# Performance work log

Measured on AMD Instinct MI355X. Metric: run time of the kernel, lower is better.

Reference implementation:

```python
"""Hybrid streaming encoder: one inference step of DEPTH layers for two request groups sharing the same weights.

Per layer (pre-RMSNorm, plain residual adds):
  h  = RMSNorm(x)
  [u | v_g | q | k | v | g] = h @ w_in                      (one combined input projection)
  A  = gMLP chunked spatial gating: gelu(u) * (W_s * LN(gelu(v_g)) + b_s), 128-position chunks,
       8 channel groups, W_s masked block-lower-triangular at CHUNK=64 granularity (chunk-causal)
  B  = sliding-window GQA (16 q heads, 4 kv heads, window 128 rounded to whole chunks) with ALiBi
       distance penalty and learned per-head attention sinks, in banded 64-query blocks
  x  = x + w_o( sigmoid(g_A) * (A @ w_pa) + sigmoid(g_B) * (B @ w_pb) )
  x  = x + w_down( gelu(causal_dwconv3(h2 @ w_up_gate)) * (h2 @ w_up_val) ),  h2 = RMSNorm(x)
y = RMSNorm_final(x)

Inputs:
  x_prompt   (BATCH, SEQ, D_MODEL)        first SEQ frames of new streams, positions 0..SEQ-1
  x_sample   (DEC_BATCH, DEC_SEQ, D_MODEL) next frames, positions PAST_LEN..PAST_LEN+DEC_SEQ-1
  cache_k    (DEPTH, DEC_BATCH, min(WINDOW, PAST_LEN), N_KV_HEADS, HEAD_DIM)  newest window K rows
  cache_v    (DEPTH, DEC_BATCH, min(WINDOW, PAST_LEN), N_KV_HEADS, HEAD_DIM)  newest window V rows
  cache_conv (DEPTH, DEC_BATCH, CONV_W - 1, D_FF)  last up-projected gate rows of the ConvFFN
  then the weights.
Returns the tuple:
  y_prompt          (BATCH, SEQ, D_MODEL)
  y_sample          (DEC_BATCH, DEC_SEQ, D_MODEL)
  new_k_prompt      (DEPTH, BATCH, min(WINDOW, SEQ), N_KV_HEADS, HEAD_DIM)
  new_v_prompt      (DEPTH, BATCH, min(WINDOW, SEQ), N_KV_HEADS, HEAD_DIM)
  new_conv_prompt   (DEPTH, BATCH, CONV_W - 1, D_FF)
  new_k_sample      (DEPTH, DEC_BATCH, DEC_SEQ, N_KV_HEADS, HEAD_DIM)
  new_v_sample      (DEPTH, DEC_BATCH, DEC_SEQ, N_KV_HEADS, HEAD_DIM)
  new_conv_sample   (DEPTH, DEC_BATCH, CONV_W - 1, D_FF)
  new_gmlp_v_sample (DEPTH, DEC_BATCH, DEC_SEQ, GMLP_WIDTH)  normalised v rows of the new gMLP chunk
"""
import jax, jax.numpy as jnp
from jax import lax

D_MODEL = 1024
BATCH = 16
SEQ = 4096
DEPTH = 1
DEC_BATCH = 32
DEC_SEQ = 64
PAST_LEN = 2048

CHUNK = 64
GMLP_CHUNK = 128
GMLP_WIDTH = 1024
GMLP_GROUPS = 8
GMLP_GROUP_DIM = GMLP_WIDTH // GMLP_GROUPS
N_HEADS = 16
N_KV_HEADS = 4
GQA_GROUP = N_HEADS // N_KV_HEADS
HEAD_DIM = 64
ATTN_WIDTH = N_HEADS * HEAD_DIM
KV_WIDTH = N_KV_HEADS * HEAD_DIM
WINDOW = 128
WIN_CHUNKS = WINDOW // CHUNK
D_FF = 2816
CONV_W = 3
EPS = 1e-6
NEG_INF = -1e30
SPLITS = [GMLP_WIDTH, 2 * GMLP_WIDTH, 2 * GMLP_WIDTH + ATTN_WIDTH,
          2 * GMLP_WIDTH + ATTN_WIDTH + KV_WIDTH, 2 * GMLP_WIDTH + ATTN_WIDTH + 2 * KV_WIDTH]
IN_COLS = 2 * GMLP_WIDTH + ATTN_WIDTH + 2 * KV_WIDTH + 2 * D_MODEL


def rms_norm(x, g):
    xf = x.astype(jnp.float32)
    y = xf * lax.rsqrt(jnp.mean(xf * xf, axis=-1, keepdims=True) + EPS)
    return (y * g.astype(jnp.float32)).astype(x.dtype)


def layer_norm(x, g, b):
    xf = x.astype(jnp.float32)
    mu = jnp.mean(xf, axis=-1, keepdims=True)
    xc = xf - mu
    y = xc * lax.rsqrt(jnp.mean(xc * xc, axis=-1, keepdims=True) + EPS)
    return (y * g.astype(jnp.float32) + b.astype(jnp.float32)).astype(x.dtype)


def alibi_slopes():
    return jnp.exp2(-8.0 * jnp.arange(1, N_HEADS + 1, dtype=jnp.float32) / N_HEADS)


def gmlp_spatial(u, vn, w_s, b_s):
    B, S, _ = u.shape
    L = min(S, GMLP_CHUNK)
    nc = S // L
    idx = jnp.arange(L)
    mask = (idx[None, :] // CHUNK) <= (idx[:, None] // CHUNK)
    w = w_s[:, :L, :L] * mask[None].astype(w_s.dtype)
    vg = vn.reshape(B, nc, L, GMLP_GROUPS, GMLP_GROUP_DIM)
    s = jnp.einsum('gts,bnsgc->bntgc', w, vg) + b_s[:, :L].T[None, None, :, :, None]
    return u * s.reshape(B, S, GMLP_WIDTH)


def sink_attend(qc, kb, vb, dist, valid, sinks):
    s = jnp.einsum('bnqhgd,bnshd->bnhgqs', qc, kb).astype(jnp.float32) * (HEAD_DIM ** -0.5)
    slopes = alibi_slopes().reshape(N_KV_HEADS, GQA_GROUP, 1, 1)
    s = jnp.where(valid, s - slopes * dist.astype(jnp.float32), NEG_INF)
    sink = sinks.astype(jnp.float32).reshape(N_KV_HEADS, GQA_GROUP, 1, 1)
    m = jnp.maximum(jnp.max(s, axis=-1, keepdims=True), sink)
    e = jnp.exp(s - m)
    p = e / (jnp.sum(e, axis=-1, keepdims=True) + jnp.exp(sink - m))
    return jnp.einsum('bnhgqs,bnshd->bnqhgd', p.astype(vb.dtype), vb)


def swa_prompt(q, k, v, sinks):
    B, S = q.shape[0], q.shape[1]
    nc = S // CHUNK
    nb = WIN_CHUNKS + 1
    pad = ((0, 0), (WINDOW, 0), (0, 0), (0, 0))
    kc = jnp.pad(k, pad).reshape(B, nc + WIN_CHUNKS, CHUNK, N_KV_HEADS, HEAD_DIM)
    vc = jnp.pad(v, pad).reshape(B, nc + WIN_CHUNKS, CHUNK, N_KV_HEADS, HEAD_DIM)
    kb = jnp.concatenate([kc[:, i:i + nc] for i in range(nb)], axis=2)
    vb = jnp.concatenate([vc[:, i:i + nc] for i in range(nb)], axis=2)
    qc = q.reshape(B, nc, CHUNK, N_KV_HEADS, GQA_GROUP, HEAD_DIM)
    qi = jnp.arange(CHUNK)
    kj = jnp.arange(nb * CHUNK)
    dist = jnp.abs(qi[:, None] + WINDOW - kj[None, :])
    kpos = jnp.arange(nc)[:, None] * CHUNK - WINDOW + kj[None, :]
    valid = (kpos >= 0)[None, :, None, None, None, :]
    o = sink_attend(qc, kb, vb, dist, valid, sinks)
    return o.reshape(B, S, ATTN_WIDTH)


def swa_sample(q, k, v, cache_k, cache_v, sinks):
    B, n = q.shape[0], q.shape[1]
    w = cache_k.shape[1]
    kb = jnp.concatenate([cache_k, k], axis=1)[:, None]
    vb = jnp.concatenate([cache_v, v], axis=1)[:, None]
    qc = q.reshape(B, 1, n, N_KV_HEADS, GQA_GROUP, HEAD_DIM)
    dist = jnp.abs(jnp.arange(n)[:, None] + w - jnp.arange(w + n)[None, :])
    valid = jnp.ones((w + n,), dtype=bool)
    o = sink_attend(qc, kb, vb, dist, valid, sinks)
    return o.reshape(B, n, ATTN_WIDTH)


def conv_ffn(h, w_up, w_conv, b_conv, w_down, conv_state):
    B, S, _ = h.shape
    up = h @ w_up
    a, val = jnp.split(up, 2, axis=-1)
    hist = jnp.zeros((B, CONV_W - 1, D_FF), a.dtype) if conv_state is None else conv_state
    a_ext = jnp.concatenate([hist, a], axis=1)
    c = b_conv + sum(w_conv[i] * a_ext[:, i:i + S] for i in range(CONV_W))
    out = (jax.nn.gelu(c) * val) @ w_down
    return out, a_ext[:, -(CONV_W - 1):]


def trunk(x, params, caches):
    (ln_mix_g, w_in, ln_v_g, ln_v_b, w_s, b_s, attn_sinks, w_pa, w_pb, w_o,
     ln_ffn_g, w_up, w_conv, b_conv, w_down, ln_final_g) = params
    B, S, _ = x.shape
    new_k, new_v, new_conv, new_gv = [], [], [], []
    for l in range(DEPTH):
        h = rms_norm(x, ln_mix_g[l])
        proj = h @ w_in[l]
        u, vg, q, k, v, gates = jnp.split(proj, SPLITS, axis=-1)
        vn = layer_norm(jax.nn.gelu(vg), ln_v_g[l], ln_v_b[l])
        a_out = gmlp_spatial(jax.nn.gelu(u), vn, w_s[l], b_s[l])
        q = q.reshape(B, S, N_HEADS, HEAD_DIM)
        k = k.reshape(B, S, N_KV_HEADS, HEAD_DIM)
        v = v.reshape(B, S, N_KV_HEADS, HEAD_DIM)
        if caches is None:
            b_out = swa_prompt(q, k, v, attn_sinks[l])
            keep = min(WINDOW, S)
            new_k.append(k[:, S - keep:])
            new_v.append(v[:, S - keep:])
            conv_state = None
        else:
            b_out = swa_sample(q, k, v, caches[0][l], caches[1][l], attn_sinks[l])
            new_k.append(k)
            new_v.append(v)
            new_gv.append(vn)
            conv_state = caches[2][l]
        gate_a, gate_b = jnp.split(jax.nn.sigmoid(gates), 2, axis=-1)
        merged = gate_a * (a_out @ w_pa[l]) + gate_b * (b_out @ w_pb[l])
        x = x + merged @ w_o[l]
        f, conv_new = conv_ffn(rms_norm(x, ln_ffn_g[l]), w_up[l], w_conv[l], b_conv[l], w_down[l], conv_state)
        new_conv.append(conv_new)
        x = x + f
    y = rms_norm(x, ln_final_g)
    gv = jnp.stack(new_gv) if caches is not None else None
    return y, jnp.stack(new_k), jnp.stack(new_v), jnp.stack(new_conv), gv


def setup_inputs(seed: int = 0) -> dict:
    key = jax.random.key(seed)
    ks = jax.random.split(key, 24)
    f32 = jnp.float32
    rows = min(WINDOW, PAST_LEN)
    nrm = lambda k, shape, s: jax.random.normal(k, shape, f32) * s
    return {
        'x_prompt': nrm(ks[0], (BATCH, SEQ, D_MODEL), 1.0),
        'x_sample': nrm(ks[1], (DEC_BATCH, DEC_SEQ, D_MODEL), 1.0),
        'cache_k': nrm(ks[2], (DEPTH, DEC_BATCH, rows, N_KV_HEADS, HEAD_DIM), 1.0),
        'cache_v': nrm(ks[3], (DEPTH, DEC_BATCH, rows, N_KV_HEADS, HEAD_DIM), 1.0),
        'cache_conv': nrm(ks[4], (DEPTH, DEC_BATCH, CONV_W - 1, D_FF), 1.0),
        'ln_mix_g': 1.0 + nrm(ks[5], (DEPTH, D_MODEL), 0.02),
        'w_in': nrm(ks[6], (DEPTH, D_MODEL, IN_COLS), D_MODEL ** -0.5),
        'ln_v_g': 1.0 + nrm(ks[7], (DEPTH, GMLP_WIDTH), 0.02),
        'ln_v_b': nrm(ks[8], (DEPTH, GMLP_WIDTH), 0.02),
        'w_s': nrm(ks[9], (DEPTH, GMLP_GROUPS, GMLP_CHUNK, GMLP_CHUNK), GMLP_CHUNK ** -0.5),
        'b_s': 1.0 + nrm(ks[10], (DEPTH, GMLP_GROUPS, GMLP_CHUNK), 0.1),
        'attn_sinks': nrm(ks[11], (DEPTH, N_HEADS), 0.5),
        'w_pa': nrm(ks[12], (DEPTH, GMLP_WIDTH, D_MODEL), GMLP_WIDTH ** -0.5),
        'w_pb': nrm(ks[13], (DEPTH, ATTN_WIDTH, D_MODEL), ATTN_WIDTH ** -0.5),
        'w_o': nrm(ks[14], (DEPTH, D_MODEL, D_MODEL), D_MODEL ** -0.5),
        'ln_ffn_g': 1.0 + nrm(ks[15], (DEPTH, D_MODEL), 0.02),
        'w_up': nrm(ks[16], (DEPTH, D_MODEL, 2 * D_FF), D_MODEL ** -0.5),
        'w_conv': nrm(ks[17], (DEPTH, CONV_W, D_FF), CONV_W ** -0.5),
        'b_conv': nrm(ks[18], (DEPTH, D_FF), 0.02),
        'w_down': nrm(ks[19], (DEPTH, D_FF, D_MODEL), D_FF ** -0.5),
        'ln_final_g': 1.0 + nrm(ks[20], (D_MODEL,), 0.02),
    }


def reference(x_prompt, x_sample, cache_k, cache_v, cache_conv, ln_mix_g, w_in, ln_v_g, ln_v_b,
              w_s, b_s, attn_sinks, w_pa, w_pb, w_o, ln_ffn_g, w_up, w_conv, b_conv, w_down, ln_final_g):
    params = (ln_mix_g, w_in, ln_v_g, ln_v_b, w_s, b_s, attn_sinks, w_pa, w_pb, w_o,
              ln_ffn_g, w_up, w_conv, b_conv, w_down, ln_final_g)
    y_prompt, new_k_prompt, new_v_prompt, new_conv_prompt, _ = trunk(x_prompt, params, None)
    y_sample, new_k_sample, new_v_sample, new_conv_sample, new_gmlp_v_sample = trunk(
        x_sample, params, (cache_k, cache_v, cache_conv))
    return (y_prompt, y_sample, new_k_prompt, new_v_prompt, new_conv_prompt,
            new_k_sample, new_v_sample, new_conv_sample, new_gmlp_v_sample)
```

## Files before the change

kernel.hip:

```cpp
#include <hip/hip_runtime.h>
#include <hip/hip_cooperative_groups.h>
#include <cstdio>
#include <cstdint>
namespace cg = cooperative_groups;

#ifndef MK_ONE_LAUNCH
#define MK_ONE_LAUNCH 1
#endif

#define LAS3 __attribute__((address_space(3)))
typedef unsigned short bf16_t;
typedef short bf16x8 __attribute__((ext_vector_type(8)));
typedef short s16x4 __attribute__((ext_vector_type(4)));
typedef float f32x4 __attribute__((ext_vector_type(4)));
typedef float f32x16 __attribute__((ext_vector_type(16)));
typedef unsigned u32x4 __attribute__((ext_vector_type(4)));
typedef unsigned u32x2 __attribute__((ext_vector_type(2)));

constexpr int DM = 1024, MP = 65536, MS = 2048, M = MP + MS, SEQ = 4096, NIN = 5632, DFF = 2816;
constexpr float EPS = 1e-6f;
constexpr size_t O_Y = 0, O_NKP = (size_t)M * DM, O_NVP = O_NKP + 524288, O_NCP = O_NVP + 524288, O_NKS = O_NCP + 90112, O_NVS = O_NKS + 524288,
                 O_NCS = O_NVS + 524288, O_NGV = O_NCS + 180224, O_END = O_NGV + 2097152;
constexpr size_t MiB = 1u << 20;
constexpr size_t WS_WIN = 1 * MiB, WS_WUP = 12 * MiB, WS_WDN = 23 * MiB, WS_WPA = 29 * MiB, WS_WPB = 31 * MiB, WS_WO = 33 * MiB;
// ... 168 lines not shown
                        for (int j = 0; j < 4; ++j) { v0[j] = gelu_t(v0[j]); v1[j] = gelu_t(v1[j]); } }
                    else if (act == 2) {
#pragma unroll
                        for (int j = 0; j < 4; ++j) { v0[j] = sigm(v0[j]); v1[j] = sigm(v1[j]); } }
                    else if (act == 3) { v0 = v0 * 0.125f; v1 = v1 * 0.125f; }
#pragma unroll
                    for (int j = 0; j < 4; ++j) { s += v0[j] + v1[j]; q += v0[j] * v0[j] + v1[j] * v1[j]; }
                    u32x4 w; w.x = cvt_pk_bf16(v0[0], v0[1]); w.y = cvt_pk_bf16(v0[2], v0[3]); w.z = cvt_pk_bf16(v1[0], v1[1]); w.w = cvt_pk_bf16(v1[2], v1[3]);
                    *(u32x4*)(rowp + bj * HALF) = w; }
                if (sidx >= 0) { s += __shfl_xor(s, 16); s += __shfl_xor(s, 32); q += __shfl_xor(q, 16); q += __shfl_xor(q, 32);
                    if (fq == 0) { float* sp = P.STATS + ((size_t)(row0 + ai * HALF + m * 16) * 16 + sidx) * 2; sp[0] = s; sp[1] = q; } }
                asm volatile("" ::: "memory"); }
        if (pn == 12 || pn == 13) {
            const bool smp = u.pm >= 256; const int j16 = u.pm & 15;
            if (smp || j16 == 15) {
                float* ob = P.out + (smp ? (pn == 12 ? O_NKS : O_NVS) : (pn == 12 ? O_NKP : O_NVP));
#pragma unroll
                for (int ai = 0; ai < 2; ++ai) { if (!smp && ai == 0) continue;
#pragma unroll
                    for (int m = 0; m < 4; ++m) { const int rl = wr * 64 + m * 16 + fr;
                        const size_t orow = smp ? (size_t)((u.pm - 256) * BM + ai * HALF + rl) : (size_t)((u.pm >> 4) * 128 + rl);
#pragma unroll
                        for (int bj = 0; bj < 2; ++bj)
#pragma unroll
                            for (int n = 0; n < 2; ++n) *(f32x4*)(ob + orow * 256 + bj * HALF + wc * 32 + 8 * fq + 4 * n) = acc[ai][bj][m][n];
                        asm volatile("" ::: "memory"); } }
            }
        }
    }
};

struct Epi3 {
    Ptrs P;
    __device__ __forceinline__ bool keep(const Unit& u) const { return u.part == 0; }
    __device__ __forceinline__ void operator()(Acc& acc, const Unit& u, int wr, int wc, int fr, int fq, LAS3 unsigned char*) const {
        asm volatile("" : "+v"(fr), "+v"(fq));
        const int row0 = u.pm * BM + wr * 64 + fr, col0 = u.pn * BM + wc * 32 + 8 * fq;
#pragma unroll
        for (int ai = 0; ai < 2; ++ai)
#pragma unroll
            for (int m = 0; m < 4; ++m) { const size_t off = (size_t)(row0 + ai * HALF + m * 16) * DM + col0;
#pragma unroll
                for (int bj = 0; bj < 2; ++bj) {
                    const u32x4 gb = *(const u32x4*)(P.GB + off + bj * HALF);
                    float b[8] = {bf_lo(gb.x), bf_hi(gb.x), bf_lo(gb.y), bf_hi(gb.y), bf_lo(gb.z), bf_hi(gb.z), bf_lo(gb.w), bf_hi(gb.w)};
#pragma unroll
                    for (int e = 0; e < 8; ++e) b[e] = fmaxf(b[e], 1e-30f);
                    if (u.part == 0) {
                        const u32x4 ga = *(const u32x4*)(P.GA + off + bj * HALF);
                        const float a[8] = {bf_lo(ga.x), bf_hi(ga.x), bf_lo(ga.y), bf_hi(ga.y), bf_lo(ga.z), bf_hi(ga.z), bf_lo(ga.w), bf_hi(ga.w)};
#pragma unroll
                        for (int e = 0; e < 8; ++e) acc[ai][bj][m][e >> 2][e & 3] *= a[e] / b[e];
                    } else {
                        float v[8];
#pragma unroll
                        for (int e = 0; e < 8; ++e) v[e] = acc[ai][bj][m][e >> 2][e & 3] * b[e];
                        u32x4 w; w.x = cvt_pk_bf16(v[0], v[1]); w.y = cvt_pk_bf16(v[2], v[3]); w.z = cvt_pk_bf16(v[4], v[5]); w.w = cvt_pk_bf16(v[6], v[7]);
                        *(u32x4*)(P.MG + off + bj * HALF) = w;
                    } } }
    }
};

struct Epi4 {
    Ptrs P;
    __device__ __forceinline__ bool keep(const Unit&) const { return false; }
    __device__ __forceinline__ void operator()(Acc& acc, const Unit& u, int wr, int wc, int fr, int fq, LAS3 unsigned char*) const {
        asm volatile("" : "+v"(fr), "+v"(fq));
        const int row0 = u.pm * BM + wr * 64 + fr, col0 = u.pn * BM + wc * 32 + 8 * fq;
        const float* xb = u.pm < 256 ? P.xp : P.xs - (size_t)MP * DM;
#pragma unroll
        for (int ai = 0; ai < 2; ++ai)
#pragma unroll
            for (int m = 0; m < 4; ++m) { const int row = row0 + ai * HALF + m * 16; const size_t off = (size_t)row * DM + col0; float q = 0.f;
#pragma unroll
                for (int bj = 0; bj < 2; ++bj) {
                    f32x4 v0 = *(const f32x4*)(xb + off + bj * HALF) + acc[ai][bj][m][0], v1 = *(const f32x4*)(xb + off + bj * HALF + 4) + acc[ai][bj][m][1];
                    *(f32x4*)(P.out + off + bj * HALF) = v0; *(f32x4*)(P.out + off + bj * HALF + 4) = v1;
                    q += (v0[0] * v0[0] + v0[1] * v0[1]) + (v0[2] * v0[2] + v0[3] * v0[3]) + (v1[0] * v1[0] + v1[1] * v1[1]) + (v1[2] * v1[2] + v1[3] * v1[3]);
                    u32x4 w; w.x = cvt_pk_bf16(v0[0], v0[1]); w.y = cvt_pk_bf16(v0[2], v0[3]); w.z = cvt_pk_bf16(v1[0], v1[1]); w.w = cvt_pk_bf16(v1[2], v1[3]);
                    *(u32x4*)(P.H + off + bj * HALF) = w; }
                q += __shfl_xor(q, 16); q += __shfl_xor(q, 32);
                if (fq == 0) P.SS1[(size_t)row * 16 + u.pn * 4 + wc] = q; }
    }
};

struct Epi5 {
    Ptrs P;
    __device__ __forceinline__ bool keep(const Unit&) const { return false; }
    __device__ __forceinline__ void operator()(const Acc& acc, const Unit& u, int wr, int wc, int fr, int fq, LAS3 unsigned char* lds) const {
        asm volatile("" : "+v"(fr), "+v"(fq));
        const int cc = wc * 32 + 8 * fq, col = u.pn * 128 + cc;
        const bool smp = u.pm >= 256; const int j16 = u.pm & 15;
        LAS3 float* bnd = (LAS3 float*)(lds + BND_OFF);
        LAS3 float* rsb = (LAS3 float*)(lds + BND_OFF + 4096) + 8;
        LAS3 float* cw = (LAS3 float*)(lds + BND_OFF + 5376);
        { const int t = threadIdx.x;
          if (t < 256) { const f32x4* sp = (const f32x4*)(P.SS1 + (size_t)(u.pm * BM + t) * 16); const f32x4 s = (sp[0] + sp[1]) + (sp[2] + sp[3]);
              rsb[t] = 1.0f / sqrtf(((s[0] + s[1]) + (s[2] + s[3])) * (1.0f / DM) + EPS); }
          const int k = t >> 7, c = t & 127; cw[t] = k < 3 ? P.w_conv[k * DFF + u.pn * 128 + c] : P.b_conv[u.pn * 128 + c]; }
        asm volatile("s_waitcnt lgkmcnt(0)" ::: "memory"); __builtin_amdgcn_s_barrier(); asm volatile("" ::: "memory");
        if (fr >= 14) {
#pragma unroll
            for (int ai = 0; ai < 2; ++ai) { const int rb = 2 * ai + wr; const float rsm = rsb[rb * 64 + 48 + fr];
#pragma unroll
                for (int n = 0; n < 2; ++n) { const f32x4 v = acc[ai][0][3][n] * rsm;
                    *(LAS3 f32x4*)(bnd + (rb * 2 + (fr - 14)) * 128 + cc + 4 * n) = v;
                    if (rb == 3) { *(f32x4*)(P.TAIL + ((size_t)u.pm * 2 + (fr - 14)) * DFF + col + 4 * n) = v;
                        if (!smp && j16 == 15) *(f32x4*)(P.out + O_NCP + ((size_t)(u.pm >> 4) * 2 + (fr - 14)) * DFF + col + 4 * n) = v; }
                    if (smp) *(f32x4*)(P.out + O_NCS + ((size_t)((u.pm - 256) * 4 + rb) * 2 + (fr - 14)) * DFF + col + 4 * n) = v; } }
        }
        asm volatile("s_waitcnt lgkmcnt(0)" ::: "memory"); __builtin_amdgcn_s_barrier(); asm volatile("" ::: "memory");
#pragma unroll
        for (int n = 0; n < 2; ++n) {
#pragma unroll
            for (int ai = 0; ai < 2; ++ai) { const int rb = 2 * ai + wr;
#pragma unroll
                for (int m = 0; m < 4; ++m) { const int rl = rb * 64 + m * 16 + fr, row = u.pm * BM + rl; float g4[4];
                    const f32x4 w0 = *(const LAS3 f32x4*)(cw + cc + 4 * n), w1 = *(const LAS3 f32x4*)(cw + 128 + cc + 4 * n), w2 = *(const LAS3 f32x4*)(cw + 256 + cc + 4 * n), bc = *(const LAS3 f32x4*)(cw + 384 + cc + 4 * n);
                    const float rsm = rsb[rl], rs1 = rsb[rl - 1], rs2 = rsb[rl - 2];
                    f32x4 B2 = (f32x4){0.f, 0.f, 0.f, 0.f}, B1 = B2;
                    if (m == 0) {
                        if (smp) { const size_t cb = (size_t)((u.pm - 256) * 4 + rb) * 2 * DFF + col + 4 * n; B2 = *(const f32x4*)(P.cache_conv + cb); B1 = *(const f32x4*)(P.cache_conv + cb + DFF); }
                        else if (rb != 0) { B2 = *(const LAS3 f32x4*)(bnd + ((rb - 1) * 2 + 0) * 128 + cc + 4 * n); B1 = *(const LAS3 f32x4*)(bnd + ((rb - 1) * 2 + 1) * 128 + cc + 4 * n); } }
#pragma unroll
                    for (int j = 0; j < 4; ++j) { const float ar = acc[ai][0][m][n][j], a = ar * rsm;
                        const float d1r = dpp<0x121>(ar), d2r = dpp<0x122>(ar);
                        float p1, p2;
                        if (m == 0) { p1 = (fr == 0) ? B1[j] : d1r * rs1; p2 = (fr == 0) ? B2[j] : ((fr == 1) ? B1[j] : d2r * rs2); }
                        else { const float ap = acc[ai][0][m > 0 ? m - 1 : 0][n][j]; const float d1p = dpp<0x121>(ap), d2p = dpp<0x122>(ap);
                            p1 = ((fr == 0) ? d1p : d1r) * rs1; p2 = ((fr < 2) ? d2p : d2r) * rs2; }
                        const float c = bc[j] + w0[j] * p2 + w1[j] * p1 + w2[j] * a;
                        g4[j] = gelu_t(c) * (acc[ai][1][m][n][j] * rsm); }
                    u32x2 w; w.x = cvt_pk_bf16(g4[0], g4[1]); w.y = cvt_pk_bf16(g4[2], g4[3]);
                    *(u32x2*)(P.G + (size_t)row * DFF + col + 4 * n) = w;
                    if (m == 0 && rb == 0 && fr < 2 && !smp && j16 != 0) {
                        *(f32x4*)(P.HALOA + ((size_t)u.pm * 2 + fr) * DFF + col + 4 * n) = acc[ai][0][0][n] * rsm;
                        *(f32x4*)(P.HALOV + ((size_t)u.pm * 2 + fr) * DFF + col + 4 * n) = acc[ai][1][0][n] * rsm; }
                    asm volatile("" ::: "memory"); __builtin_amdgcn_sched_barrier(0);
                }
            }
        }
    }
};

struct Epi6 {
    Ptrs P;
    __device__ __forceinline__ bool keep(const Unit&) const { return false; }
    __device__ __forceinline__ void operator()(Acc& acc, const Unit& u, int wr, int wc, int fr, int fq, LAS3 unsigned char*) const {
        asm volatile("" : "+v"(fr), "+v"(fq));
        const int row0 = u.pm * BM + wr * 64 + fr, col0 = u.pn * BM + wc * 32 + 8 * fq;
#pragma unroll
        for (int ai = 0; ai < 2; ++ai)
#pragma unroll
            for (int m = 0; m < 4; ++m) { float* yp = P.out + (size_t)(row0 + ai * HALF + m * 16) * DM + col0;
#pragma unroll
                for (int bj = 0; bj < 2; ++bj) { const f32x4 v0 = *(const f32x4*)(yp + bj * HALF) + acc[ai][bj][m][0], v1 = *(const f32x4*)(yp + bj * HALF + 4) + acc[ai][bj][m][1];
                    *(f32x4*)(yp + bj * HALF) = v0; *(f32x4*)(yp + bj * HALF + 4) = v1; } }
    }
};
}

__device__ __forceinline__ void transpose_item(const float* W, int K, int N, bf16_t* WT, LAS3 float* scr, int item, int lane, const float* kscale, int mode) {
    const int nblk = N / 32, kb = item / nblk, nb = item % nblk, k0 = 64 * kb, n0 = 32 * nb;
#pragma unroll 8
    for (int i = 0; i < 32; ++i) { const int kk = 2 * i + (lane >> 5); float w = W[(size_t)(k0 + kk) * N + n0 + (lane & 31)]; if (kscale) w *= kscale[k0 + kk]; scr[kk * 33 + (lane & 31)] = w; }
    asm volatile("s_waitcnt lgkmcnt(0)" ::: "memory");
    int r0 = n0;
    if (mode == 1) { const int hv = n0 >= DFF ? 1 : 0, nn = n0 - hv * DFF; r0 = (nn >> 7) * 256 + hv * 128 + (nn & 127); }
    const int c = lane & 7;
#pragma unroll
    for (int j = 0; j < 4; ++j) { const int n = (lane >> 3) + 8 * j; const LAS3 float* s = scr + (8 * c) * 33 + n;
        u32x4 o; o.x = cvt_pk_bf16(s[0 * 33], s[1 * 33]); o.y = cvt_pk_bf16(s[2 * 33], s[3 * 33]); o.z = cvt_pk_bf16(s[4 * 33], s[5 * 33]); o.w = cvt_pk_bf16(s[6 * 33], s[7 * 33]);
        *(u32x4*)(WT + (size_t)(r0 + n) * K + k0 + 8 * c) = o; }
    asm volatile("s_waitcnt lgkmcnt(0)" ::: "memory");
}

__device__ __forceinline__ void spatial_unit(LAS3 unsigned char* lds, const Ptrs& P, int su, int& g_loaded) {
    const int tid = threadIdx.x, wid = __builtin_amdgcn_readfirstlane(tid >> 6), lane = tid & 63, fr = lane & 15, fq = lane >> 4;
    const int g = su & 7, ck = su >> 3; const bool smp = ck >= 512;
    const int nrows = smp ? 64 : 128, row0 = smp ? MP + (ck - 512) * 64 : ck * 128;
    LAS3 unsigned char* WsB = lds;
    LAS3 unsigned char* VnT = lds + 34816;
    if (g != g_loaded) {
#pragma unroll
        for (int i = 0; i < 8; ++i) { const int e = tid + 512 * i, t = e >> 5, s4 = (e & 31) * 4;
            f32x4 w = *(const f32x4*)(P.w_s + ((size_t)g * 128 + t) * 128 + s4);
            if (t < 64 && s4 >= 64) w = (f32x4){0.f, 0.f, 0.f, 0.f};
            u32x2 o; o.x = cvt_pk_bf16(w[0], w[1]); o.y = cvt_pk_bf16(w[2], w[3]);
            *(LAS3 u32x2*)(WsB + t * 272 + s4 * 2) = o; }
        g_loaded = g;
    }
    { const int srow = tid >> 2, c0 = (tid & 3) * 32;
      if (srow < nrows) { const int row = row0 + srow;
        const f32x4* sp = (const f32x4*)(P.STATS + (size_t)row * 32); float s = 0.f, q = 0.f;
#pragma unroll
        for (int i = 0; i < 8; ++i) { const f32x4 v = sp[i]; s += v[0] + v[2]; q += v[1] + v[3]; }
        const float mean = s * (1.0f / DM), var = fmaxf(q * (1.0f / DM) - mean * mean, 0.f), rstd = 1.0f / sqrtf(var + EPS);
#pragma unroll
        for (int i = 0; i < 4; ++i) { const int c = c0 + 8 * i; const u32x4 gv = *(const u32x4*)(P.VG + (size_t)row * DM + g * 128 + c);
            const float x[8] = {bf_lo(gv.x), bf_hi(gv.x), bf_lo(gv.y), bf_hi(gv.y), bf_lo(gv.z), bf_hi(gv.z), bf_lo(gv.w), bf_hi(gv.w)};
            const f32x4 lg0 = *(const f32x4*)(P.ln_v_g + g * 128 + c), lg1 = *(const f32x4*)(P.ln_v_g + g * 128 + c + 4), lb0 = *(const f32x4*)(P.ln_v_b + g * 128 + c), lb1 = *(const f32x4*)(P.ln_v_b + g * 128 + c + 4);
            float vn[8];
#pragma unroll
            for (int e = 0; e < 8; ++e) vn[e] = (x[e] - mean) * rstd * (e < 4 ? lg0[e & 3] : lg1[e & 3]) + (e < 4 ? lb0[e & 3] : lb1[e & 3]);
            if (smp) { float* o = P.out + O_NGV + (size_t)(row - MP) * DM + g * 128 + c; *(f32x4*)o = (f32x4){vn[0], vn[1], vn[2], vn[3]}; *(f32x4*)(o + 4) = (f32x4){vn[4], vn[5], vn[6], vn[7]}; }
#pragma unroll
            for (int e = 0; e < 8; e += 2) { const unsigned w = cvt_pk_bf16(vn[e], vn[e + 1]);
                *(LAS3 unsigned short*)(VnT + (c + e) * 272 + srow * 2) = (unsigned short)(w & 0xffffu); *(LAS3 unsigned short*)(VnT + (c + e + 1) * 272 + srow * 2) = (unsigned short)(w >> 16); } }
      } }
    __syncthreads();
    if (wid * 16 < nrows) {
        f32x4 acc[8];
#pragma unroll
        for (int nb = 0; nb < 8; ++nb) acc[nb] = (f32x4){0.f, 0.f, 0.f, 0.f};
        const int nks = wid < 4 ? 2 : 4;
        for (int ks = 0; ks < nks; ++ks) { const bf16x8 af = *(const LAS3 bf16x8*)(WsB + (wid * 16 + fr) * 272 + (32 * ks + 8 * fq) * 2);
#pragma unroll
            for (int nb = 0; nb < 8; ++nb) { const int c = 32 * (nb >> 1) + 8 * (fr >> 2) + 4 * (nb & 1) + (fr & 3);
                const bf16x8 bfv = *(const LAS3 bf16x8*)(VnT + c * 272 + (32 * ks + 8 * fq) * 2);
                acc[nb] = __builtin_amdgcn_mfma_f32_16x16x32_bf16(bfv, af, acc[nb], 0, 0, 0); } }
        const int t = wid * 16 + fr, row = row0 + t; const float bs = P.b_s[g * 128 + t];
#pragma unroll
        for (int p = 0; p < 4; ++p) { bf16_t* up = P.U + (size_t)row * DM + g * 128 + 32 * p + 8 * fq; const u32x4 uv = *(const u32x4*)up;
            const float x[8] = {bf_lo(uv.x), bf_hi(uv.x), bf_lo(uv.y), bf_hi(uv.y), bf_lo(uv.z), bf_hi(uv.z), bf_lo(uv.w), bf_hi(uv.w)}; float o[8];
#pragma unroll
            for (int e = 0; e < 8; ++e) o[e] = x[e] * (acc[2 * p + (e >> 2)][e & 3] + bs);
            u32x4 w; w.x = cvt_pk_bf16(o[0], o[1]); w.y = cvt_pk_bf16(o[2], o[3]); w.z = cvt_pk_bf16(o[4], o[5]); w.w = cvt_pk_bf16(o[6], o[7]);
            *(u32x4*)up = w; }
    }
    __syncthreads();
}

__device__ __forceinline__ void attn_unit(LAS3 unsigned char* lds, const Ptrs& P, int au) {
    const int tid = threadIdx.x, wid = __builtin_amdgcn_readfirstlane(tid >> 6), lane = tid & 63, l31 = lane & 31, hi = lane >> 5;
    const int hk = au & 3, ch = au >> 2; const bool smp = ch >= 1024;
    const int qrow0 = ch * 64, kmin = smp ? 0 : max(0, 128 - 64 * (ch & 63));
    LAS3 unsigned char* Ks = lds;
    LAS3 unsigned char* VT = lds + 27648;
#pragma unroll
    for (int i = 0; i < 3; ++i) { const int e = tid + 512 * i, kj = e >> 3, part = e & 7;
        u32x4 kv = (u32x4){0u, 0u, 0u, 0u}, vv = kv;
        if (smp && kj < 128) { const size_t o = (((size_t)(ch - 1024) * 128 + kj) * 4 + hk) * 64 + part * 8;
            const f32x4 k0 = *(const f32x4*)(P.cache_k + o), k1 = *(const f32x4*)(P.cache_k + o + 4), v0 = *(const f32x4*)(P.cache_v + o), v1 = *(const f32x4*)(P.cache_v + o + 4);
            kv.x = cvt_pk_bf16(k0[0], k0[1]); kv.y = cvt_pk_bf16(k0[2], k0[3]); kv.z = cvt_pk_bf16(k1[0], k1[1]); kv.w = cvt_pk_bf16(k1[2], k1[3]);
            vv.x = cvt_pk_bf16(v0[0], v0[1]); vv.y = cvt_pk_bf16(v0[2], v0[3]); vv.z = cvt_pk_bf16(v1[0], v1[1]); vv.w = cvt_pk_bf16(v1[2], v1[3]); }
        else if (kj >= kmin) { const size_t o = (size_t)(qrow0 - 128 + kj) * 256 + hk * 64 + part * 8; kv = *(const u32x4*)(P.KB + o); vv = *(const u32x4*)(P.VB + o); }
        *(LAS3 u32x4*)(Ks + kj * 144 + part * 16) = kv;
        const unsigned vw[4] = {vv.x, vv.y, vv.z, vv.w};
#pragma unroll
        for (int x = 0; x < 4; ++x) { *(LAS3 unsigned short*)(VT + (part * 8 + 2 * x) * 400 + kj * 2) = (unsigned short)(vw[x] & 0xffffu); *(LAS3 unsigned short*)(VT + (part * 8 + 2 * x + 1) * 400 + kj * 2) = (unsigned short)(vw[x] >> 16); } }
    const int h = hk * 4 + (wid >> 1), qi = 32 * (wid & 1) + l31;
    bf16_t* qp = P.Q + (size_t)(qrow0 + qi) * DM + h * 64;
    bf16x8 qf[4];
#pragma unroll
    for (int s = 0; s < 4; ++s) qf[s] = *(const bf16x8*)(qp + 16 * s + 8 * hi);
    const float slope = exp2f(-0.5f * (float)(h + 1)), sink = P.sinks[h];
    __syncthreads();
    f32x16 st[6];
#pragma unroll
    for (int kb = 0; kb < 6; ++kb) { f32x16 a;
#pragma unroll
        for (int r = 0; r < 16; ++r) a[r] = 0.f;
#pragma unroll
        for (int s = 0; s < 4; ++s) { const bf16x8 kf = *(const LAS3 bf16x8*)(Ks + (32 * kb + l31) * 144 + (16 * s + 8 * hi) * 2); a = __builtin_amdgcn_mfma_f32_32x32x16_bf16(kf, qf[s], a, 0, 0, 0); }
        st[kb] = a; }
    float mx = -1e30f;
#pragma unroll
    for (int kb = 0; kb < 6; ++kb)
#pragma unroll
        for (int r = 0; r < 16; ++r) { const int key = 32 * kb + (r & 3) + 8 * (r >> 2) + 4 * hi; const int d = qi + 128 - key; const float dist = (float)(d < 0 ? -d : d);
            float s = st[kb][r] - slope * dist; if (key < kmin) s = -1e30f; st[kb][r] = s; mx = fmaxf(mx, s); }
    mx = fmaxf(mx, __shfl_xor(mx, 32)); mx = fmaxf(mx, sink);
    float sum = 0.f;
#pragma unroll
    for (int kb = 0; kb < 6; ++kb)
#pragma unroll
        for (int r = 0; r < 16; ++r) { const float e = __builtin_amdgcn_exp2f((st[kb][r] - mx) * 1.4426950409f); st[kb][r] = e; sum += e; }
    sum += __shfl_xor(sum, 32);
    const float inv = 1.0f / (sum + __builtin_amdgcn_exp2f((sink - mx) * 1.4426950409f));
    f32x16 o0, o1;
#pragma unroll
    for (int r = 0; r < 16; ++r) { o0[r] = 0.f; o1[r] = 0.f; }
#pragma unroll
    for (int kb = 0; kb < 6; ++kb)
#pragma unroll
        for (int s2 = 0; s2 < 2; ++s2) {
            u32x4 pw; pw.x = cvt_pk_bf16(st[kb][8 * s2 + 0], st[kb][8 * s2 + 1]); pw.y = cvt_pk_bf16(st[kb][8 * s2 + 2], st[kb][8 * s2 + 3]);
            pw.z = cvt_pk_bf16(st[kb][8 * s2 + 4], st[kb][8 * s2 + 5]); pw.w = cvt_pk_bf16(st[kb][8 * s2 + 6], st[kb][8 * s2 + 7]);
            const bf16x8 pf = __builtin_bit_cast(bf16x8, pw);
            const int ko = (32 * kb + 16 * s2 + 4 * hi) * 2;
            { const u32x2 a = *(const LAS3 u32x2*)(VT + l31 * 400 + ko), b = *(const LAS3 u32x2*)(VT + l31 * 400 + ko + 16);
              const bf16x8 vf = __builtin_bit_cast(bf16x8, ((u32x4){a.x, a.y, b.x, b.y})); o0 = __builtin_amdgcn_mfma_f32_32x32x16_bf16(vf, pf, o0, 0, 0, 0); }
            { const u32x2 a = *(const LAS3 u32x2*)(VT + (32 + l31) * 400 + ko), b = *(const LAS3 u32x2*)(VT + (32 + l31) * 400 + ko + 16);
              const bf16x8 vf = __builtin_bit_cast(bf16x8, ((u32x4){a.x, a.y, b.x, b.y})); o1 = __builtin_amdgcn_mfma_f32_32x32x16_bf16(vf, pf, o1, 0, 0, 0); }
        }
#pragma unroll
    for (int rq = 0; rq < 4; ++rq) {
        u32x2 w0; w0.x = cvt_pk_bf16(o0[4 * rq] * inv, o0[4 * rq + 1] * inv); w0.y = cvt_pk_bf16(o0[4 * rq + 2] * inv, o0[4 * rq + 3] * inv);
        u32x2 w1; w1.x = cvt_pk_bf16(o1[4 * rq] * inv, o1[4 * rq + 1] * inv); w1.y = cvt_pk_bf16(o1[4 * rq + 2] * inv, o1[4 * rq + 3] * inv);
        *(u32x2*)(qp + 8 * rq + 4 * hi) = w0; *(u32x2*)(qp + 32 + 8 * rq + 4 * hi) = w1; }
    __syncthreads();
}

struct Args { const float* in[21]; float* out; unsigned char* ws; int ph_lo, ph_hi; };
constexpr int N_PHASES = 9;

__global__ void __launch_bounds__(512, 2) mk_fwd(Args args) {
    extern __shared__ __attribute__((aligned(16))) unsigned char lds_raw[];
    LAS3 unsigned char* lds = (LAS3 unsigned char*)lds_raw;
    const int tid = threadIdx.x, lane = tid & 63, wave = __builtin_amdgcn_readfirstlane(tid >> 6);
    const int G = gridDim.x, bx = blockIdx.x;
    Ptrs P;
    P.xp = args.in[0]; P.xs = args.in[1]; P.cache_k = args.in[2]; P.cache_v = args.in[3]; P.cache_conv = args.in[4]; P.ln_mix_g = args.in[5]; P.w_in = args.in[6]; P.ln_v_g = args.in[7];
    P.ln_v_b = args.in[8]; P.w_s = args.in[9]; P.b_s = args.in[10]; P.sinks = args.in[11]; P.w_pa = args.in[12]; P.w_pb = args.in[13]; P.w_o = args.in[14]; P.ln_ffn_g = args.in[15];
    P.w_up = args.in[16]; P.w_conv = args.in[17]; P.b_conv = args.in[18]; P.w_down = args.in[19]; P.ln_final_g = args.in[20];
    P.out = args.out; unsigned char* ws = args.ws;
    P.WIN = (bf16_t*)(ws + WS_WIN); P.WUP = (bf16_t*)(ws + WS_WUP); P.WDN = (bf16_t*)(ws + WS_WDN); P.WPA = (bf16_t*)(ws + WS_WPA); P.WPB = (bf16_t*)(ws + WS_WPB); P.WO = (bf16_t*)(ws + WS_WO);
    P.H = (bf16_t*)(ws + WS_H); P.U = (bf16_t*)(ws + WS_U); P.VG = (bf16_t*)(ws + WS_VG); P.Q = (bf16_t*)(ws + WS_Q); P.GA = (bf16_t*)(ws + WS_GA); P.GB = (bf16_t*)(ws + WS_GB);
    P.KB = (bf16_t*)(ws + WS_K); P.VB = (bf16_t*)(ws + WS_V); P.G = (bf16_t*)(ws + WS_G); P.MG = (bf16_t*)(ws + WS_MG);
    P.STATS = (float*)(ws + WS_STATS); P.SS1 = (float*)(ws + WS_SS1); P.HALOA = (float*)(ws + WS_HALOA); P.HALOV = (float*)(ws + WS_HALOV); P.TAIL = (float*)(ws + WS_TAIL);
    const int lo = args.ph_lo, hi = args.ph_hi;
#ifndef PH_MASK
#define PH_MASK 0x1ff
#endif
#define IN(k) (((PH_MASK >> (k)) & 1) && lo <= (k) && (k) < hi)
#define SEAM(k) do { if (IN(k) && IN((k) + 1)) cg::this_grid().sync(); } while (0)
    const int gw = bx * 8 + wave, NGW = G * 8;

    if (IN(0)) {
        LAS3 float* scr = (LAS3 float*)(lds + wave * 16384);
        constexpr int I_IN = (DM / 64) * (NIN / 32), I_SQ = (DM / 64) * (DM / 32), I_DN = (DFF / 64) * (DM / 32);
        constexpr int NITEMS = 2 * I_IN + 3 * I_SQ + I_DN;
        for (int it = gw; it < NITEMS; it += NGW) {
            int r = it;
            if (r < I_IN) { transpose_item(P.w_in, DM, NIN, P.WIN, scr, r, lane, nullptr, 0); continue; } r -= I_IN;
            if (r < I_IN) { transpose_item(P.w_up, DM, NIN, P.WUP, scr, r, lane, P.ln_ffn_g, 1); continue; } r -= I_IN;
            if (r < I_SQ) { transpose_item(P.w_pa, DM, DM, P.WPA, scr, r, lane, nullptr, 0); continue; } r -= I_SQ;
            if (r < I_SQ) { transpose_item(P.w_pb, DM, DM, P.WPB, scr, r, lane, nullptr, 0); continue; } r -= I_SQ;
            if (r < I_SQ) { transpose_item(P.w_o, DM, DM, P.WO, scr, r, lane, nullptr, 0); continue; } r -= I_SQ;
            transpose_item(P.w_down, DFF, DM, P.WDN, scr, r, lane, nullptr, 0);
        }
        f32x4 gm[4];
#pragma unroll
        for (int j = 0; j < 4; ++j) gm[j] = ((const f32x4*)P.ln_mix_g)[lane + 64 * j];
        for (int m = gw; m < M; m += NGW) {
            const float* xr = m < MP ? P.xp + (size_t)m * DM : P.xs + (size_t)(m - MP) * DM;
            f32x4 v[4]; float s = 0.f;
#pragma unroll
            for (int j = 0; j < 4; ++j) { v[j] = ((const f32x4*)xr)[lane + 64 * j]; s += (v[j][0] * v[j][0] + v[j][1] * v[j][1]) + (v[j][2] * v[j][2] + v[j][3] * v[j][3]); }
            const float rstd = 1.0f / sqrtf(wave_sum(s) * (1.0f / DM) + EPS);
            u32x2* o8 = (u32x2*)(P.H + (size_t)m * DM) + lane;
#pragma unroll
            for (int j = 0; j < 4; ++j) { u32x2 w; w.x = cvt_pk_bf16(v[j][0] * rstd * gm[j][0], v[j][1] * rstd * gm[j][1]); w.y = cvt_pk_bf16(v[j][2] * rstd * gm[j][2], v[j][3] * rstd * gm[j][3]); o8[64 * j] = w; }
        }
    }
    SEAM(0);
    if (IN(1)) {
        pg8::Gemm g{P.H, P.WIN, P.H, P.WIN, DM}; pg8::TileOrder S; S.init(M, NIN, G, bx, 1); pg8::Epi1 E{P};
        pg8::gemm_phase(lds, g, S, E);
    }
    SEAM(1);
    if (IN(2)) {
        int g_loaded = -1;
        for (int su = bx; su < (512 + 32) * 8; su += G) spatial_unit(lds, P, su, g_loaded);
        for (int au = bx; au < (1024 + 32) * 4; au += G) attn_unit(lds, P, au);
    }
    SEAM(2);
    if (IN(3)) {
        pg8::Gemm g{P.U, P.WPA, P.Q, P.WPB, DM}; pg8::TileOrder S; S.init(M, DM, G, bx, 2); pg8::Epi3 E{P};
        pg8::gemm_phase(lds, g, S, E);
    }
    SEAM(3);
    if (IN(4)) {
        pg8::Gemm g{P.MG, P.WO, P.MG, P.WO, DM}; pg8::TileOrder S; S.init(M, DM, G, bx, 1); pg8::Epi4 E{P};
        pg8::gemm_phase(lds, g, S, E);
    }
    SEAM(4);
    if (IN(5)) {
        pg8::Gemm g{P.H, P.WUP, P.H, P.WUP, DM}; pg8::TileOrder S; S.init(M, NIN, G, bx, 1); pg8::Epi5 E{P};
        pg8::gemm_phase(lds, g, S, E);
    }
    SEAM(5);
    if (IN(6)) {
        const int total = 256 * DFF;
        for (int e = bx * 512 + tid; e < total; e += G * 512) { const int pm = e / DFF, col = e - pm * DFF; if ((pm & 15) == 0) continue;
            const float a0 = P.HALOA[((size_t)pm * 2) * DFF + col], a1 = P.HALOA[((size_t)pm * 2 + 1) * DFF + col], v0 = P.HALOV[((size_t)pm * 2) * DFF + col], v1 = P.HALOV[((size_t)pm * 2 + 1) * DFF + col];
            const float p2 = P.TAIL[((size_t)(pm - 1) * 2) * DFF + col], p1 = P.TAIL[((size_t)(pm - 1) * 2 + 1) * DFF + col];
            const float w0 = P.w_conv[col], w1 = P.w_conv[DFF + col], w2 = P.w_conv[2 * DFF + col], bc = P.b_conv[col];
            const float c0 = bc + w0 * p2 + w1 * p1 + w2 * a0, c1 = bc + w0 * p1 + w1 * a0 + w2 * a1;
            const unsigned w = cvt_pk_bf16(gelu_t(c0) * v0, gelu_t(c1) * v1);
            P.G[(size_t)(pm * 256) * DFF + col] = (bf16_t)(w & 0xffffu); P.G[(size_t)(pm * 256 + 1) * DFF + col] = (bf16_t)(w >> 16); }
    }
    SEAM(6);
    if (IN(7)) {
        pg8::Gemm g{P.G, P.WDN, P.G, P.WDN, DFF}; pg8::TileOrder S; S.init(M, DM, G, bx, 1); pg8::Epi6 E{P};
        pg8::gemm_phase(lds, g, S, E);
    }
    SEAM(7);
    if (IN(8)) {
        f32x4 gm[4];
#pragma unroll
        for (int j = 0; j < 4; ++j) gm[j] = ((const f32x4*)P.ln_final_g)[lane + 64 * j];
        for (int m = gw; m < M; m += NGW) {
            f32x4* yr = (f32x4*)(P.out + (size_t)m * DM) + lane;
            f32x4 v[4]; float s = 0.f;
#pragma unroll
            for (int j = 0; j < 4; ++j) { v[j] = yr[64 * j]; s += (v[j][0] * v[j][0] + v[j][1] * v[j][1]) + (v[j][2] * v[j][2] + v[j][3] * v[j][3]); }
            const float rstd = 1.0f / sqrtf(wave_sum(s) * (1.0f / DM) + EPS);
#pragma unroll
            for (int j = 0; j < 4; ++j) yr[64 * j] = v[j] * rstd * gm[j];
        }
    }
#undef IN
#undef SEAM
}

extern "C" void kernel_launch(void* const* d_in, const int* in_sizes, int n_in, void* d_out, int out_size, void* d_ws, size_t ws_size, hipStream_t stream) {
    static int grid = 0;
    if (grid == 0) {
        if (n_in != 21 || in_sizes[0] != MP * DM || (size_t)out_size != O_END || ws_size < WS_END) {
            fprintf(stderr, "kernel_launch: shape mismatch: n_in %d in0 %d out %d ws %zu (need %zu)\n", n_in, n_in > 0 ? in_sizes[0] : -1, out_size, ws_size, (size_t)WS_END); grid = -1; return; }
        int dev = 0, cus = 0, per_cu = 0;
        (void)hipGetDevice(&dev); (void)hipDeviceGetAttribute(&cus, hipDeviceAttributeMultiprocessorCount, dev);
        if (hipFuncSetAttribute((const void*)mk_fwd, hipFuncAttributeMaxDynamicSharedMemorySize, LDS_BYTES) != hipSuccess) { fprintf(stderr, "kernel_launch: hipFuncSetAttribute failed\n"); grid = -1; return; }
        if (hipOccupancyMaxActiveBlocksPerMultiprocessor(&per_cu, (const void*)mk_fwd, 512, LDS_BYTES) != hipSuccess || per_cu < 1) { fprintf(stderr, "kernel_launch: occupancy query says %d\n", per_cu); per_cu = 1; }
        (void)hipGetLastError();
        grid = cus * 1;
        fprintf(stderr, "kernel_launch: cus %d per_cu %d grid %d\n", cus, per_cu, grid);
    }
    if (grid < 0) return;
    Args a{};
    for (int i = 0; i < 21; ++i) a.in[i] = (const float*)d_in[i];
    a.out = (float*)d_out; a.ws = (unsigned char*)d_ws;
#if MK_ONE_LAUNCH
    a.ph_lo = 0; a.ph_hi = N_PHASES;
    void* kargs[] = {&a};
    hipError_t e = hipLaunchCooperativeKernel((const void*)mk_fwd, dim3(grid), dim3(512), kargs, LDS_BYTES, stream);
    if (e != hipSuccess) fprintf(stderr, "kernel_launch: cooperative launch failed: %s (grid %d)\n", hipGetErrorString(e), grid);
#else
    for (int k = 0; k < N_PHASES; ++k) { a.ph_lo = k; a.ph_hi = k + 1; hipLaunchKernelGGL(mk_fwd, dim3(grid), dim3(512), LDS_BYTES, stream, a); }
#endif
}
```

Before: 3.302 ms.

## Replace cooperative grid sync with hierarchical per-XCD atomic barrier

```diff
diff --git a/kernel.hip b/kernel.hip
--- a/kernel.hip
+++ b/kernel.hip
@@ -494,6 +494,67 @@
     __syncthreads();
 }
 
+#define XB_TMO      128
+#define XB_XCNT(j)  (256  + 64 * (j))
+#define XB_XSUB(j)  (1280 + 64 * (j))
+#define XB_XGEN(j)  (2304 + 64 * (j))
+#define XB_TOP      3328
+#define XB_TOPGEN   3392
+#define XCD_BAR_WORDS 3456
+#define XB_SPIN_CAP (1u << 18)
+__device__ __forceinline__ unsigned xb_ld(unsigned* p)              { return __hip_atomic_load(p, __ATOMIC_RELAXED, __HIP_MEMORY_SCOPE_AGENT); }
+__device__ __forceinline__ unsigned xb_add(unsigned* p, unsigned v) { return __hip_atomic_fetch_add(p, v, __ATOMIC_RELAXED, __HIP_MEMORY_SCOPE_AGENT); }
+__device__ __forceinline__ unsigned xb_xcc_id() { return (unsigned)__builtin_amdgcn_s_getreg((3 << 11) | 20) & 0xFu; }
+#define XB_SPIN(cond, bar) do { unsigned _sp = 0; while (cond) { __builtin_amdgcn_s_sleep(1); \
+    if ((++_sp & 255u) == 0u) { if (xb_ld(&(bar)[XB_TMO])) break; if (_sp > XB_SPIN_CAP) { atomicAdd(&(bar)[XB_TMO], 1u); break; } } } } while (0)
+struct XcdBarrier { unsigned* bar; unsigned x; volatile LAS3 unsigned* st; };
+__device__ __forceinline__ XcdBarrier xcd_barrier_post(unsigned* bar, volatile LAS3 unsigned* st) {
+    XcdBarrier b; b.bar = bar; b.x = xb_xcc_id(); b.st = st;
+    if (threadIdx.x == 0) (void)xb_add(&bar[XB_XCNT(b.x)], 1u);
+    return b;
+}
+__device__ __forceinline__ void xcd_barrier_complete(unsigned* bar, unsigned x, unsigned& nloc, unsigned& nx) {
+    const unsigned G = gridDim.x * gridDim.y * gridDim.z;
+    unsigned sum, cnt, mine, sp = 0u;
+    for (;;) {
+        sum = 0u; cnt = 0u; mine = 0u;
+#pragma unroll
+        for (unsigned j = 0; j < 16; ++j) { const unsigned c = xb_ld(&bar[XB_XCNT(j)]); sum += c; cnt += (c > 0u) ? 1u : 0u; mine = (j == x) ? c : mine; }
+        if (sum == G) break;
+        __builtin_amdgcn_s_sleep(1);
+        if ((++sp & 255u) == 0u) { if (xb_ld(&bar[XB_TMO])) break; if (sp > XB_SPIN_CAP) { atomicAdd(&bar[XB_TMO], 1u); break; } }
+    }
+    nloc = mine > 0u ? mine : 1u; nx = cnt > 0u ? cnt : 1u;
+}
+__device__ __forceinline__ void xcd_barrier(const XcdBarrier& b) {
+    asm volatile("s_waitcnt vmcnt(0)" ::: "memory");
+    __syncthreads();
+    if (threadIdx.x == 0) {
+        unsigned* bar = b.bar;
+        __builtin_amdgcn_s_waitcnt(0);
+        unsigned nloc = b.st[0], nx = b.st[1];
+        if (nloc == 0u) { xcd_barrier_complete(bar, b.x, nloc, nx); b.st[0] = nloc; b.st[1] = nx; }
+        const unsigned old = xb_add(&bar[XB_XSUB(b.x)], 1u);
+        const unsigned gen = old / nloc;
+        if (old + 1u == (gen + 1u) * nloc) {
+            __builtin_amdgcn_fence(__ATOMIC_RELEASE, "agent");
+            asm volatile("s_waitcnt vmcnt(0)" ::: "memory");
+            const unsigned og = xb_add(&bar[XB_TOP], 1u);
+            const unsigned tg = og / nx;
+            if (og + 1u == (tg + 1u) * nx) xb_add(&bar[XB_TOPGEN], 1u);
+            else XB_SPIN(xb_ld(&bar[XB_TOPGEN]) == tg, bar);
+            __builtin_amdgcn_fence(__ATOMIC_ACQUIRE, "agent");
+            xb_add(&bar[XB_XGEN(b.x)], 1u);
+            asm volatile("s_waitcnt vmcnt(0)" ::: "memory");
+        } else {
+            XB_SPIN(xb_ld(&bar[XB_XGEN(b.x)]) == gen, bar);
+            __builtin_amdgcn_fence(__ATOMIC_ACQUIRE, "agent");
+            asm volatile("s_waitcnt vmcnt(0)" ::: "memory");
+        }
+    }
+    __syncthreads();
+}
+
 struct Args { const float* in[21]; float* out; unsigned char* ws; int ph_lo, ph_hi; };
 constexpr int N_PHASES = 9;
 
@@ -512,11 +573,16 @@
     P.KB = (bf16_t*)(ws + WS_K); P.VB = (bf16_t*)(ws + WS_V); P.G = (bf16_t*)(ws + WS_G); P.MG = (bf16_t*)(ws + WS_MG);
     P.STATS = (float*)(ws + WS_STATS); P.SS1 = (float*)(ws + WS_SS1); P.HALOA = (float*)(ws + WS_HALOA); P.HALOV = (float*)(ws + WS_HALOV); P.TAIL = (float*)(ws + WS_TAIL);
     const int lo = args.ph_lo, hi = args.ph_hi;
+    if (hi > 1000) cg::this_grid().sync();
+    volatile LAS3 unsigned* bst = (volatile LAS3 unsigned*)(lds + BND_OFF + 8192);
+    if (tid == 0) { bst[0] = 0u; bst[1] = 0u; }
+    __syncthreads();
+    const XcdBarrier bar = xcd_barrier_post((unsigned*)ws, bst);
 #ifndef PH_MASK
 #define PH_MASK 0x1ff
 #endif
 #define IN(k) (((PH_MASK >> (k)) & 1) && lo <= (k) && (k) < hi)
-#define SEAM(k) do { if (IN(k) && IN((k) + 1)) cg::this_grid().sync(); } while (0)
+#define SEAM(k) do { if (IN(k) && IN((k) + 1)) xcd_barrier(bar); } while (0)
     const int gw = bx * 8 + wave, NGW = G * 8;
 
     if (IN(0)) {
@@ -621,6 +687,7 @@
         fprintf(stderr, "kernel_launch: cus %d per_cu %d grid %d\n", cus, per_cu, grid);
     }
     if (grid < 0) return;
+    if (hipMemsetAsync(d_ws, 0, 16384, stream) != hipSuccess) { fprintf(stderr, "kernel_launch: memset failed\n"); return; }
     Args a{};
     for (int i = 0; i < 21; ++i) a.in[i] = (const float*)d_in[i];
     a.out = (float*)d_out; a.ws = (unsigned char*)d_ws;
```

Result: faster. 3.152 ms (-4.5%).
